# Kernel tuning notes

Hardware: AMD Instinct MI355X
Metric: run time of the kernel (lower is better)

The kernel has to match this reference:

```python
"""Hybrid bidirectional encoder trunk: DEPTH post-norm DeepNorm layers.

Token-mixing sub-layer: one combined input projection whose output columns are
partitioned into three parallel head groups that all read the same input:
  * Hyena order-2 gated long convolution (512 channels, 8 groups x 64): centred
    width-3 short conv on (v, x1, x2), bidirectional implicit filters of length
    SEQ from a Sin-FFN over sinusoidal position features times an exponential
    decay window, applied by FFT with zero padding to 2L;
  * differential attention (4 heads, q/k halves of dim 64, values of dim 128,
    rotary theta=10000 on the full q/k head dim, learned lambda, per-head RMS
    sub-norm, swept over 128-query blocks);
  * memory cross-attention (4 heads of dim 128) into 256 memory tokens.
Group outputs are concatenated (1536) and mapped by one output projection:
  x <- LayerNorm(alpha * x + mix(x)).
Channel sub-layer: gated MLP with a centred width-3 depthwise conv between the
up-projection and the SiLU gate:  x <- LayerNorm(alpha * x + ffn(x)).

Inputs: x (BATCH, SEQ, D_MODEL), mem (BATCH, 256, D_MODEL), per-layer weights
stacked on a leading DEPTH axis.  Output: (BATCH, SEQ, D_MODEL).
"""
import math
import jax
import jax.numpy as jnp
from jax import lax

D_MODEL = 1024
BATCH = 16
SEQ = 2048
DEPTH = 1

MEM_TOKENS = 256
HYENA_WIDTH = 512
HYENA_ORDER = 2
FILTER_EMB = 33
FILTER_HIDDEN = 64
FILTER_OUT_SCALE = 0.1
HYENA_TARGET = 1e-2
HYENA_FAST_DECAY_PCT = 0.3
HYENA_SLOW_DECAY_PCT = 1.5
HYENA_MIN_DECAY = math.log(HYENA_TARGET) / HYENA_FAST_DECAY_PCT
HYENA_MAX_DECAY = math.log(HYENA_TARGET) / HYENA_SLOW_DECAY_PCT
DIFF_HEADS = 4
DIFF_HEAD_DIM = 64
DIFF_WIDTH = DIFF_HEADS * 2 * DIFF_HEAD_DIM
MEM_HEADS = 4
MEM_HEAD_DIM = 128
MEM_WIDTH = MEM_HEADS * MEM_HEAD_DIM
MIX_WIDTH = HYENA_WIDTH + DIFF_WIDTH + MEM_WIDTH
IN_WIDTH = 3 * HYENA_WIDTH + 3 * DIFF_WIDTH + MEM_WIDTH
D_FF = 2816
SHORT_CONV = 3
ROPE_THETA = 10000.0
Q_BLOCK = 128
LN_EPS = 1e-5
RMS_EPS = 1e-5
DEEPNORM_ALPHA = (2.0 * DEPTH) ** 0.25
DEEPNORM_BETA = (8.0 * DEPTH) ** -0.25


def layer_norm(x, g, b):
    xf = x.astype(jnp.float32)
    mu = jnp.mean(xf, axis=-1, keepdims=True)
    xc = xf - mu
    var = jnp.mean(xc * xc, axis=-1, keepdims=True)
    return (xc * lax.rsqrt(var + LN_EPS) * g.astype(jnp.float32) + b.astype(jnp.float32)).astype(x.dtype)


def dwconv3(x, w, b):
    xp = jnp.pad(x, ((0, 0), (1, 1), (0, 0)))
    return xp[:, :-2] * w[0] + xp[:, 1:-1] * w[1] + xp[:, 2:] * w[2] + b


def rope_tables(seq_len, dim):
    inv_freq = ROPE_THETA ** (-jnp.arange(0, dim, 2, dtype=jnp.float32) / dim)
    ang = jnp.arange(seq_len, dtype=jnp.float32)[:, None] * inv_freq[None, :]
    ang = jnp.concatenate([ang, ang], axis=-1)
    return jnp.cos(ang), jnp.sin(ang)


def apply_rope(t, cos, sin):
    half = t.shape[-1] // 2
    tf = t.astype(jnp.float32)
    rot = jnp.concatenate([-tf[..., half:], tf[..., :half]], axis=-1)
    return (tf * cos + rot * sin).astype(t.dtype)


def hyena_filter_spectrum(seq_len, w1, b1, freq, w2, b2, w3):
    '''rfft of the bidirectional implicit filters laid out on 2L points: (L+1, ORDER, C).'''
    f32 = jnp.float32
    t = jnp.linspace(0.0, 1.0, seq_len, dtype=f32)[:, None]
    bands = (FILTER_EMB - 1) // 2
    fr = jnp.linspace(1e-4, bands - 1, bands, dtype=f32)[None, :]
    w = 2.0 * math.pi * jnp.arange(seq_len, dtype=f32)[:, None] / seq_len
    z = jnp.concatenate([t, jnp.cos(fr * w), -jnp.sin(fr * w)], axis=-1)
    freq = freq.astype(f32)
    h = jnp.sin(freq * (z @ w1.astype(f32) + b1.astype(f32)))
    h = jnp.sin(freq * (h @ w2.astype(f32) + b2.astype(f32)))
    h = h @ w3.astype(f32)
    deltas = jnp.abs(jnp.linspace(HYENA_MIN_DECAY, HYENA_MAX_DECAY, HYENA_WIDTH, dtype=f32))
    decay = jnp.exp(-t * deltas[None, :])
    h = h.reshape(seq_len, HYENA_ORDER, 2, HYENA_WIDTH) * decay[:, None, None, :]
    h_fwd, h_bwd = h[:, :, 0], h[:, :, 1]
    k = jnp.concatenate([h_fwd, jnp.zeros_like(h_fwd[:1]), h_bwd[:0:-1]], axis=0)
    return jnp.fft.rfft(k, axis=0)


def fft_long_conv(z, k_f, bias):
    L = z.shape[1]
    z_f = jnp.fft.rfft(z, n=2 * L, axis=1)
    y = jnp.fft.irfft(z_f * k_f[None], n=2 * L, axis=1)[:, :L]
    return y + z * bias


def hyena_mixer(u, conv_w, conv_b, k_f, bias):
    u = dwconv3(u, conv_w, conv_b).astype(jnp.float32)
    v, x1, x2 = jnp.split(u, 3, axis=-1)
    bias = bias.astype(jnp.float32)
    z = x1 * fft_long_conv(v, k_f[:, 0], bias[0])
    z = x2 * fft_long_conv(z, k_f[:, 1], bias[1])
    return z


def diff_attention(q, k, v, lam_params, subln_g, lambda_init):
    B, S = q.shape[0], q.shape[1]
    d = DIFF_HEAD_DIM
    cos, sin = rope_tables(S, d)
    q = apply_rope(jnp.transpose(q, (0, 2, 3, 1, 4)), cos, sin)
    k = apply_rope(jnp.transpose(k, (0, 2, 3, 1, 4)), cos, sin)
    v = jnp.transpose(v, (0, 2, 1, 3))
    lp = lam_params.astype(jnp.float32)
    lam = jnp.exp(jnp.sum(lp[0] * lp[1])) - jnp.exp(jnp.sum(lp[2] * lp[3])) + lambda_init
    scale = d ** -0.5
    n_blk = S // Q_BLOCK
    q_blocks = jnp.moveaxis(q.reshape(B, DIFF_HEADS, 2, n_blk, Q_BLOCK, d), 3, 0)

    def attend(q_blk):
        s = jnp.einsum('bhcqd,bhckd->bhcqk', q_blk, k).astype(jnp.float32) * scale
        p = jax.nn.softmax(s, axis=-1)
        a = p[:, :, 0] - lam * p[:, :, 1]
        return jnp.einsum('bhqk,bhke->bhqe', a.astype(v.dtype), v)

    o = lax.map(attend, q_blocks)
    o = jnp.moveaxis(o, 0, 2).reshape(B, DIFF_HEADS, S, 2 * d)
    of = o.astype(jnp.float32)
    of = of * lax.rsqrt(jnp.mean(of * of, axis=-1, keepdims=True) + RMS_EPS)
    of = of * subln_g.astype(jnp.float32) * (1.0 - lambda_init)
    return jnp.transpose(of, (0, 2, 1, 3)).reshape(B, S, DIFF_WIDTH).astype(v.dtype)


def memory_attention(q, mem, w_kv):
    B, S = q.shape[0], q.shape[1]
    M = mem.shape[1]
    q = q.reshape(B, S, MEM_HEADS, MEM_HEAD_DIM)
    kv = mem @ w_kv
    k, v = jnp.split(kv, 2, axis=-1)
    k = k.reshape(B, M, MEM_HEADS, MEM_HEAD_DIM)
    v = v.reshape(B, M, MEM_HEADS, MEM_HEAD_DIM)
    s = jnp.einsum('bshd,bmhd->bhsm', q, k).astype(jnp.float32) * (MEM_HEAD_DIM ** -0.5)
    p = jax.nn.softmax(s, axis=-1)
    o = jnp.einsum('bhsm,bmhd->bshd', p.astype(v.dtype), v)
    return o.reshape(B, S, MEM_WIDTH)


def setup_inputs(seed: int = 0) -> dict:
    key = jax.random.key(seed)
    ks = jax.random.split(key, 24)
    f32 = jnp.float32

    def nrm(k, shape, scale):
        return jax.random.normal(k, shape, f32) * scale

    L = DEPTH
    return {
        'x': nrm(ks[0], (BATCH, SEQ, D_MODEL), 1.0),
        'mem': nrm(ks[1], (BATCH, MEM_TOKENS, D_MODEL), 1.0),
        'w_in': nrm(ks[2], (L, D_MODEL, IN_WIDTH), D_MODEL ** -0.5),
        'hy_conv_w': nrm(ks[3], (L, SHORT_CONV, 3 * HYENA_WIDTH), SHORT_CONV ** -0.5),
        'hy_conv_b': nrm(ks[4], (L, 3 * HYENA_WIDTH), 0.02),
        'hy_w1': nrm(ks[5], (L, FILTER_EMB, FILTER_HIDDEN), FILTER_EMB ** -0.5),
        'hy_b1': nrm(ks[6], (L, FILTER_HIDDEN), 0.1),
        'hy_freq': 1.0 + nrm(ks[7], (L, FILTER_HIDDEN), 0.1),
        'hy_w2': nrm(ks[8], (L, FILTER_HIDDEN, FILTER_HIDDEN), FILTER_HIDDEN ** -0.5),
        'hy_b2': nrm(ks[9], (L, FILTER_HIDDEN), 0.1),
        'hy_w3': nrm(ks[10], (L, FILTER_HIDDEN, 2 * HYENA_ORDER * HYENA_WIDTH), FILTER_OUT_SCALE * FILTER_HIDDEN ** -0.5),
        'hy_bias': nrm(ks[11], (L, HYENA_ORDER, HYENA_WIDTH), 0.5),
        'diff_lambda': nrm(ks[12], (L, 4, DIFF_HEAD_DIM), 0.1),
        'diff_subln_g': 1.0 + nrm(ks[13], (L, 2 * DIFF_HEAD_DIM), 0.02),
        'mem_w_kv': nrm(ks[14], (L, D_MODEL, 2 * MEM_WIDTH), D_MODEL ** -0.5),
        'w_out': nrm(ks[15], (L, MIX_WIDTH, D_MODEL), DEEPNORM_BETA * MIX_WIDTH ** -0.5),
        'ln1_g': 1.0 + nrm(ks[16], (L, D_MODEL), 0.02),
        'ln1_b': nrm(ks[17], (L, D_MODEL), 0.02),
        'ffn_w_up': nrm(ks[18], (L, D_MODEL, 2 * D_FF), D_MODEL ** -0.5),
        'ffn_conv_w': nrm(ks[19], (L, SHORT_CONV, 2 * D_FF), SHORT_CONV ** -0.5),
        'ffn_conv_b': nrm(ks[20], (L, 2 * D_FF), 0.02),
        'ffn_w_down': nrm(ks[21], (L, D_FF, D_MODEL), DEEPNORM_BETA * D_FF ** -0.5),
        'ln2_g': 1.0 + nrm(ks[22], (L, D_MODEL), 0.02),
        'ln2_b': nrm(ks[23], (L, D_MODEL), 0.02),
    }


def reference(x, mem, w_in, hy_conv_w, hy_conv_b, hy_w1, hy_b1, hy_freq, hy_w2, hy_b2, hy_w3,
              hy_bias, diff_lambda, diff_subln_g, mem_w_kv, w_out, ln1_g, ln1_b,
              ffn_w_up, ffn_conv_w, ffn_conv_b, ffn_w_down, ln2_g, ln2_b):
    B, S = x.shape[0], x.shape[1]
    s1 = 3 * HYENA_WIDTH
    s2 = s1 + DIFF_WIDTH
    s3 = s2 + DIFF_WIDTH
    s4 = s3 + DIFF_WIDTH
    for l in range(DEPTH):
        lambda_init = 0.8 - 0.6 * math.exp(-0.3 * l)
        proj = x @ w_in[l]
        hy_u, dq, dk, dv, mq = jnp.split(proj, [s1, s2, s3, s4], axis=-1)
        k_f = hyena_filter_spectrum(S, hy_w1[l], hy_b1[l], hy_freq[l], hy_w2[l], hy_b2[l], hy_w3[l])
        y_h = hyena_mixer(hy_u, hy_conv_w[l], hy_conv_b[l], k_f, hy_bias[l]).astype(x.dtype)
        y_d = diff_attention(dq.reshape(B, S, DIFF_HEADS, 2, DIFF_HEAD_DIM),
                             dk.reshape(B, S, DIFF_HEADS, 2, DIFF_HEAD_DIM),
                             dv.reshape(B, S, DIFF_HEADS, 2 * DIFF_HEAD_DIM),
                             diff_lambda[l], diff_subln_g[l], lambda_init)
        y_m = memory_attention(mq, mem, mem_w_kv[l])
        mix = jnp.concatenate([y_h, y_d, y_m], axis=-1) @ w_out[l]
        x = layer_norm(DEEPNORM_ALPHA * x + mix, ln1_g[l], ln1_b[l])
        h = dwconv3(x @ ffn_w_up[l], ffn_conv_w[l], ffn_conv_b[l])
        g, u = jnp.split(h, 2, axis=-1)
        y = (jax.nn.silu(g) * u) @ ffn_w_down[l]
        x = layer_norm(DEEPNORM_ALPHA * x + y, ln2_g[l], ln2_b[l])
    return x
```

## Files before the change

### kernel.hip

```cpp
#include <hip/hip_runtime.h>
#include <hip/hip_cooperative_groups.h>
#include <cstdio>
#include <cstdint>
namespace cg = cooperative_groups;
#define LAS __attribute__((address_space(3)))
namespace pg8 {
#define PG8_LAS __attribute__((address_space(3)))
typedef unsigned short bf16_t;
typedef short bf16x8 __attribute__((ext_vector_type(8)));
typedef float f32x4 __attribute__((ext_vector_type(4)));
typedef unsigned u32x4 __attribute__((ext_vector_type(4)));
constexpr int BM = 256, BK = 64, HALF = 128, HTB = HALF * BK * 2  , STAGE_BYTES = 8 * HTB, NXCD = 8, WGM = 8;

__host__ __device__ __forceinline__ int lds_byte(int r, int c) { const int st = (r >> 4) * 2 + (c >> 5), rr = r & 15, cc = c & 31, ob = rr * 64 + cc * 2; return st * 1024 + (ob ^ (((ob >> 9) & 1) << 5)); }
__host__ __device__ __forceinline__ void stage_rc(int b, int& R, int& C) { const int st = b / 1024, sb = b % 1024, swz = sb ^ (((sb >> 9) & 1) << 5); R = (st >> 1) * 16 + swz / 64; C = (st & 1) * 32 + (swz % 64) / 2; }
__host__ __device__ __forceinline__ int perm32(int rho) { const int n = rho >> 4, i = rho & 15; return 8 * (i >> 2) + 4 * n + (i & 3); }

struct Unit { int pm, pn; };
struct Gemm { const bf16_t* A; const bf16_t* Bt; int M, N, K; };

struct StaticOrder {
    int nM, nN, nwg, G, c;
    __host__ __device__ void init(int M, int N, int G_, int c_) { nM = M / BM; nN = N / BM; nwg = nM * nN; G = G_; c = c_; }
    __host__ __device__ bool next(int i, Unit& u) const {
// ... 219 lines not shown
    const int base = (tid / S) * 8 * S + (tid % S);
#pragma unroll
    for (int k = 0; k < 8; ++k) X[padi(base + S * k)] = v[k];
}
#ifndef FFT_HOST
template <int S> FFT_FN void twid_fill(fftbuf_t TW, int tid) {
    constexpr int P = (S == 512) ? 0 : (S == 64) ? 1 : 2;
    const int j = tid % S; const float rev = (float)j * (1.0f / (8.0f * S));
    const cplx w1 = mk2(cos2pi(rev), -sin2pi(rev)), w2 = cmul(w1, w1), w4 = cmul(w2, w2);
    TW[(3 * P + 0) * 512 + tid] = w1; TW[(3 * P + 1) * 512 + tid] = w2; TW[(3 * P + 2) * 512 + tid] = w4;
}
template <int S, bool INV> FFT_FN void twidL(cplx (&v)[8], fftbuf_t TW, int tid) {
    constexpr int P = (S == 512) ? 0 : (S == 64) ? 1 : 2;
    cplx w1 = TW[(3 * P + 0) * 512 + tid], w2 = TW[(3 * P + 1) * 512 + tid], w4 = TW[(3 * P + 2) * 512 + tid];
    if (INV) { w1.y = -w1.y; w2.y = -w2.y; w4.y = -w4.y; }
    const cplx w3 = cmul(w2, w1), w5 = cmul(w4, w1), w6 = cmul(w4, w2), w7 = cmul(w4, w3);
    v[1] = cmul(v[1], w1); v[2] = cmul(v[2], w2); v[3] = cmul(v[3], w3); v[4] = cmul(v[4], w4);
    v[5] = cmul(v[5], w5); v[6] = cmul(v[6], w6); v[7] = cmul(v[7], w7);
}
FFT_FN void fft_fwdL(fftbuf_t X, fftbuf_t TW, int tid, cplx (&v)[8]) {
    dft8<false>(v); twidL<512, false>(v, TW, tid); st8<512>(X, tid, v); FFT_SYNC();
    ld8<64>(X, tid, v); dft8<false>(v); twidL<64, false>(v, TW, tid); st8<64>(X, tid, v); FFT_SYNC();
    ld8<8>(X, tid, v); dft8<false>(v); twidL<8, false>(v, TW, tid); st8<8>(X, tid, v); FFT_SYNC();
    ld8<1>(X, tid, v); dft8<false>(v);
}
FFT_FN void fft_invL(fftbuf_t X, fftbuf_t TW, int tid, cplx (&v)[8]) {
    dft8<true>(v); st8<1>(X, tid, v); FFT_SYNC();
    ld8<8>(X, tid, v); twidL<8, true>(v, TW, tid); dft8<true>(v); st8<8>(X, tid, v); FFT_SYNC();
    ld8<64>(X, tid, v); twidL<64, true>(v, TW, tid); dft8<true>(v); st8<64>(X, tid, v); FFT_SYNC();
    ld8<512>(X, tid, v); twidL<512, true>(v, TW, tid); dft8<true>(v);
}
FFT_FN void fft_fwd(fftbuf_t X, int tid, cplx (&v)[8]) {
    dft8<false>(v); twid<512, false>(v, tid); st8<512>(X, tid, v); FFT_SYNC();
    ld8<64>(X, tid, v); dft8<false>(v); twid<64, false>(v, tid); st8<64>(X, tid, v); FFT_SYNC();
    ld8<8>(X, tid, v); dft8<false>(v); twid<8, false>(v, tid); st8<8>(X, tid, v); FFT_SYNC();
    ld8<1>(X, tid, v); dft8<false>(v);
}
FFT_FN void fft_inv(fftbuf_t X, int tid, cplx (&v)[8]) {
    dft8<true>(v); st8<1>(X, tid, v); FFT_SYNC();
    ld8<8>(X, tid, v); twid<8, true>(v, tid); dft8<true>(v); st8<8>(X, tid, v); FFT_SYNC();
    ld8<64>(X, tid, v); twid<64, true>(v, tid); dft8<true>(v); st8<64>(X, tid, v); FFT_SYNC();
    ld8<512>(X, tid, v); twid<512, true>(v, tid); dft8<true>(v);
}
#endif

struct OneUnit { int pm, pn; bool on;
    __device__ __forceinline__ bool next(int i, pg8::Unit& u) const { if (!on || i > 0) return false; u.pm = pm; u.pn = pn; return true; }
    __device__ __forceinline__ void a_ready(const pg8::Unit&) const {}
    __device__ __forceinline__ void done(const pg8::Unit&) const {}
    __device__ __forceinline__ long a_off(const pg8::Unit& u, size_t tstep) const { return (long)((size_t)u.pm * tstep); }
    __device__ __forceinline__ int lda(int K) const { return K; }
    __device__ __forceinline__ size_t kstep_a() const { return 128; } };

struct EpiB {
    static constexpr bool PERM = true, AFTER_DRAIN = false;
    bf16_t* O; int ldc;
    __device__ __forceinline__ void operator()(const f32x4 (&acc)[2][2][4][2], const pg8::Unit& u, int wr, int wc, int fr, int fq) const {
        const int row0 = u.pm * 256 + wr * 64 + fr, col0 = u.pn * 256 + wc * 32 + 8 * fq;
#pragma unroll
        for (int ai = 0; ai < 2; ++ai)
#pragma unroll
            for (int m = 0; m < 4; ++m) { bf16_t* rowp = O + (size_t)(row0 + ai * 128 + m * 16) * ldc + col0;
#pragma unroll
                for (int bj = 0; bj < 2; ++bj) { const f32x4 v0 = acc[ai][bj][m][0], v1 = acc[ai][bj][m][1];
                    u32x4 w; w.x = pk2(v0[0], v0[1]); w.y = pk2(v0[2], v0[3]); w.z = pk2(v1[0], v1[1]); w.w = pk2(v1[2], v1[3]);
                    *(u32x4*)(rowp + bj * 128) = w; } }
    }
};
struct EpiRope {
    static constexpr bool PERM = true, AFTER_DRAIN = false;
    bf16_t* O; const float2* rope;
    __device__ __forceinline__ void operator()(const f32x4 (&acc)[2][2][4][2], const pg8::Unit& u, int wr, int wc, int fr, int fq) const {
        const int row0 = u.pm * 256 + wr * 64 + fr, col0 = u.pn * 256 + wc * 32 + 8 * fq;
        const bool rot = u.pn < 4;
#pragma unroll
        for (int ai = 0; ai < 2; ++ai)
#pragma unroll
            for (int m = 0; m < 4; ++m) { const int row = row0 + ai * 128 + m * 16; bf16_t* rowp = O + (size_t)row * MIXW + col0;
#pragma unroll
                for (int bj = 0; bj < 2; ++bj) { f32x4 v0 = acc[ai][bj][m][0], v1 = acc[ai][bj][m][1];
                    if (rot) { const int pos = row & (SEQ - 1), i0 = ((col0 + bj * 128) & 63) >> 1;
                        const f32x4* rp = (const f32x4*)(rope + pos * 32 + i0); const f32x4 r0 = rp[0], r1 = rp[1];
                        f32x4 o0, o1;
                        o0[0] = v0[0] * r0[0] - v0[1] * r0[1]; o0[1] = v0[1] * r0[0] + v0[0] * r0[1];
                        o0[2] = v0[2] * r0[2] - v0[3] * r0[3]; o0[3] = v0[3] * r0[2] + v0[2] * r0[3];
                        o1[0] = v1[0] * r1[0] - v1[1] * r1[1]; o1[1] = v1[1] * r1[0] + v1[0] * r1[1];
                        o1[2] = v1[2] * r1[2] - v1[3] * r1[3]; o1[3] = v1[3] * r1[2] + v1[2] * r1[3];
                        v0 = o0; v1 = o1; }
                    u32x4 w; w.x = pk2(v0[0], v0[1]); w.y = pk2(v0[2], v0[3]); w.z = pk2(v1[0], v1[1]); w.w = pk2(v1[2], v1[3]);
                    *(u32x4*)(rowp + bj * 128) = w; } }
    }
};
constexpr int XCH_OFF = 131072 + 1024;
__device__ __forceinline__ void stat_put(LAS cplx* ST, int rowl, int wc, int fq, float s1, float s2, bool first) {
    s1 += __shfl_xor(s1, 16); s2 += __shfl_xor(s2, 16); s1 += __shfl_xor(s1, 32); s2 += __shfl_xor(s2, 32);
    if (fq == 0) { LAS cplx* p = ST + rowl * 4 + wc; cplx v; v.x = s1; v.y = s2; if (!first) { const cplx o = *p; v.x += o.x; v.y += o.y; } *p = v; }
}
struct EpiRes {
    static constexpr bool PERM = false, AFTER_DRAIN = false;
    const float* X; float* O; LAS unsigned char* lds; mutable int ecnt;
    __device__ __forceinline__ void operator()(const f32x4 (&acc)[2][2][4][2], const pg8::Unit& u, int wr, int wc, int fr, int fq) const {
        const int row0 = u.pm * 256 + wr * 64 + fr, col0 = u.pn * 256 + wc * 32 + 4 * fq;
        LAS cplx* ST = (LAS cplx*)(lds + XCH_OFF) + (ecnt & 1) * 1024; const bool first = true; ++ecnt;
#pragma unroll
        for (int ai = 0; ai < 2; ++ai) {
            f32x4 xv[4][2][2];
#pragma unroll
            for (int m = 0; m < 4; ++m)
#pragma unroll
                for (int bj = 0; bj < 2; ++bj)
#pragma unroll
                    for (int n = 0; n < 2; ++n) xv[m][bj][n] = *(const f32x4*)(X + (size_t)(row0 + ai * 128 + m * 16) * DM + col0 + bj * 128 + 16 * n);
            asm volatile("" ::: "memory");
#pragma unroll
            for (int m = 0; m < 4; ++m) { float s1 = 0.f, s2 = 0.f;
#pragma unroll
                for (int bj = 0; bj < 2; ++bj)
#pragma unroll
                    for (int n = 0; n < 2; ++n) { const f32x4 o = acc[ai][bj][m][n] + xv[m][bj][n] * ALPHA;
                        *(f32x4*)(O + (size_t)(row0 + ai * 128 + m * 16) * DM + col0 + bj * 128 + 16 * n) = o;
                        s1 += (o[0] + o[1]) + (o[2] + o[3]); s2 += (o[0] * o[0] + o[1] * o[1]) + (o[2] * o[2] + o[3] * o[3]); }
                stat_put(ST, ai * 128 + wr * 64 + m * 16 + fr, wc, fq, s1, s2, first); }
        }
    }
};
struct EpiRes2 {
    static constexpr bool PERM = false, AFTER_DRAIN = false;
    const float* R; float* O; const float2* stat; const float* g; const float* b; LAS unsigned char* lds; mutable int ecnt;
    __device__ __forceinline__ void operator()(const f32x4 (&acc)[2][2][4][2], const pg8::Unit& u, int wr, int wc, int fr, int fq) const {
        const int row0 = u.pm * 256 + wr * 64 + fr, col0 = u.pn * 256 + wc * 32 + 4 * fq;
        LAS cplx* ST = (LAS cplx*)(lds + XCH_OFF) + (ecnt & 1) * 1024; const bool first = true; ++ecnt;
#pragma unroll
        for (int ai = 0; ai < 2; ++ai)
#pragma unroll
            for (int bj = 0; bj < 2; ++bj) {
                f32x4 rv[4][2], gv[2], bv[2]; float2 st[4];
#pragma unroll
                for (int m = 0; m < 4; ++m) { const int row = row0 + ai * 128 + m * 16; st[m] = stat[row];
#pragma unroll
                    for (int n = 0; n < 2; ++n) rv[m][n] = *(const f32x4*)(R + (size_t)row * DM + col0 + bj * 128 + 16 * n); }
#pragma unroll
                for (int n = 0; n < 2; ++n) { gv[n] = *(const f32x4*)(g + col0 + bj * 128 + 16 * n); bv[n] = *(const f32x4*)(b + col0 + bj * 128 + 16 * n); }
                asm volatile("" ::: "memory");
#pragma unroll
                for (int m = 0; m < 4; ++m) { float s1 = 0.f, s2 = 0.f;
#pragma unroll
                    for (int n = 0; n < 2; ++n) { const f32x4 x1 = (rv[m][n] - st[m].x) * st[m].y * gv[n] + bv[n]; const f32x4 o = acc[ai][bj][m][n] + x1 * ALPHA;
                        *(f32x4*)(O + (size_t)(row0 + ai * 128 + m * 16) * DM + col0 + bj * 128 + 16 * n) = o;
                        s1 += (o[0] + o[1]) + (o[2] + o[3]); s2 += (o[0] * o[0] + o[1] * o[1]) + (o[2] * o[2] + o[3] * o[3]); }
                    stat_put(ST, ai * 128 + wr * 64 + m * 16 + fr, wc, fq, s1, s2, first && bj == 0); }
            }
    }
};
struct PairOrder : pg8::StaticOrder {
    bool pair;
    __device__ __forceinline__ static int vcu_of(int c) { return (c & 7) * 32 + (c >> 3); }
    __device__ __forceinline__ bool next(int i, pg8::Unit& u) const {
        if (!pair) return pg8::StaticOrder::next(i, u);
        if (i > 1) return false;
        const int v = vcu_of(c); u.pm = 2 * (v >> 2) + i; u.pn = v & 3; return true; }
};
struct KbOrder : pg8::StaticOrder {
    __device__ __forceinline__ int lda(int) const { return 64; }
    __device__ __forceinline__ size_t kstep_a() const { return (size_t)NT * 64 * 2; }
};
struct PairKb : PairOrder {
    __device__ __forceinline__ int lda(int) const { return 64; }
    __device__ __forceinline__ size_t kstep_a() const { return (size_t)NT * 64 * 2; }
};
struct RevOrder : pg8::StaticOrder {
    __device__ __forceinline__ bool next(int i, pg8::Unit& u) const { const int rounds = (nwg + G - 1) / G; if (i >= rounds) return false; return pg8::StaticOrder::next(rounds - 1 - i, u); }
};
constexpr int CWL_OFF = 131072 + 1024 + 8192;
struct FfnOrder : pg8::StaticOrder {
    const float* cw; const float* cb; LAS unsigned char* lds; mutable int cnt;
    __device__ __forceinline__ long a_off(const pg8::Unit& u, size_t) const { return ((long)u.pm * 254 - 1) * (long)(DM * 2); }
    __device__ __forceinline__ void a_ready(const pg8::Unit& u) const {
        const int tid = threadIdx.x, w = __builtin_amdgcn_readfirstlane(tid >> 6), lane = tid & 63, buf = cnt & 1; ++cnt;
        const float* src = (w < 3) ? cw + (size_t)w * (2 * DFF) : (w < 6) ? cw + (size_t)(w - 3) * (2 * DFF) + DFF : (w == 6) ? cb : cb + DFF;
        src += u.pn * 128 + lane * 4;
        if (lane < 32) __builtin_amdgcn_global_load_lds((const unsigned*)src, (LAS unsigned*)(lds + CWL_OFF + buf * 4096 + w * 512), 16, 0, 0);
    }
};
constexpr int FFN_MT = 130;
__device__ __forceinline__ float dpp_ror1(float v)  { return __int_as_float(__builtin_amdgcn_update_dpp(0, __float_as_int(v), 0x121, 0xF, 0xF, false)); }
__device__ __forceinline__ float dpp_ror15(float v) { return __int_as_float(__builtin_amdgcn_update_dpp(0, __float_as_int(v), 0x12F, 0xF, 0xF, false)); }
struct EpiFfn {
    static constexpr bool PERM = true, AFTER_DRAIN = false;
    bf16_t* ACT; LAS unsigned char* lds; mutable int ecnt;
    __device__ __forceinline__ void operator()(const f32x4 (&acc)[2][2][4][2], const pg8::Unit& u, int wr, int wc, int fr, int fq) const {
        LAS float* XC = (LAS float*)(lds + XCH_OFF);
        const LAS float* WL = (const LAS float*)(lds + CWL_OFF + (ecnt & 1) * 4096); ++ecnt;
        const int colw = wc * 32 + 8 * fq;
        if (fr == 0 || fr == 15) {
            const int edge = (fr == 15) ? 1 : 0, m = (fr == 15) ? 3 : 0;
#pragma unroll
            for (int ai = 0; ai < 2; ++ai)
#pragma unroll
                for (int bj = 0; bj < 2; ++bj)
#pragma unroll
                    for (int n = 0; n < 2; ++n) { const f32x4 v = (m == 0) ? acc[ai][bj][0][n] : acc[ai][bj][3][n];
                        *(LAS f32x4*)(XC + ((ai * 2 + wr) * 2 + edge) * 256 + bj * 128 + colw + 4 * n) = v; }
        }
        asm volatile("s_waitcnt lgkmcnt(0)" ::: "memory"); __builtin_amdgcn_s_barrier(); asm volatile("" ::: "memory");
        const int slot0 = wr * 64 + fr, row_base = u.pm * 254 - 1;
#pragma unroll
        for (int bj = 0; bj < 2; ++bj) {
            const int gc = (u.pn * 256 + bj * 128 + colw) >> 1;
            const LAS float* wl = WL + ((bj * 128 + colw) >> 1);
            f32x4 wg[3], wu[3];
#pragma unroll
            for (int j = 0; j < 3; ++j) { wg[j] = *(const LAS f32x4*)(wl + j * 128); wu[j] = *(const LAS f32x4*)(wl + (3 + j) * 128); }
            const f32x4 bg = *(const LAS f32x4*)(wl + 6 * 128), bu = *(const LAS f32x4*)(wl + 7 * 128);
#pragma unroll
            for (int ai = 0; ai < 2; ++ai) {
                const int gidx = ai * 2 + wr;
                f32x4 pe[2], ne[2];
#pragma unroll
                for (int n = 0; n < 2; ++n) {
                    pe[n] = (gidx > 0) ? *(const LAS f32x4*)(XC + (((gidx - 1) * 2) + 1) * 256 + bj * 128 + colw + 4 * n) : (f32x4){0.f, 0.f, 0.f, 0.f};
                    ne[n] = (gidx < 3) ? *(const LAS f32x4*)(XC + (((gidx + 1) * 2) + 0) * 256 + bj * 128 + colw + 4 * n) : (f32x4){0.f, 0.f, 0.f, 0.f}; }
#pragma unroll
                for (int m = 0; m < 4; ++m) {
                    const int slot = ai * 128 + slot0 + m * 16, row = row_base + slot, t = row & (SEQ - 1);
                    f32x4 hv[2];
#pragma unroll
                    for (int n = 0; n < 2; ++n) {
                        const f32x4 cur = acc[ai][bj][m][n], prv = acc[ai][bj][m == 0 ? 0 : m - 1][n], nxt = acc[ai][bj][m == 3 ? 3 : m + 1][n];
                        f32x4 up, dn;
#pragma unroll
                        for (int e = 0; e < 4; ++e) { up[e] = dpp_ror1(fr == 15 ? prv[e] : cur[e]); dn[e] = dpp_ror15(fr == 0 ? nxt[e] : cur[e]); }
                        if (m == 0 && fr == 0) up = pe[n];
                        if (m == 3 && fr == 15) dn = ne[n];
                        if (t == 0) up = (f32x4){0.f, 0.f, 0.f, 0.f};
                        if (t == SEQ - 1) dn = (f32x4){0.f, 0.f, 0.f, 0.f};
                        const f32x4 w0 = n ? wu[0] : wg[0], w1 = n ? wu[1] : wg[1], w2 = n ? wu[2] : wg[2], bb = n ? bu : bg;
                        hv[n] = w0 * up + w1 * cur + w2 * dn + bb; }
                    if (slot >= 1 && slot <= 254 && row < NT) {
                        float o[4];
#pragma unroll
                        for (int e = 0; e < 4; ++e) { const float g = hv[0][e]; o[e] = g * __builtin_amdgcn_rcpf(1.0f + __expf(-g)) * hv[1][e]; }
                        u32x2 w; w.x = pk2(o[0], o[1]); w.y = pk2(o[2], o[3]);
                        *(u32x2*)(ACT + ((size_t)(gc >> 6) * NT + row) * 64 + (gc & 63)) = w; }
                }
            }
        }
    }
};

__device__ __forceinline__ int win_row(int n) {
    if (n < 1536) return 1536 + n;
    if (n < 2560) { const int q = n - 1536, blk = q >> 6, d = q & 63; return blk * 64 + 2 * (d & 31) + (d >> 5); }
    if (n < 3072) return 512 + n;
    return n - 2048;
}
template <int MODE> __device__ __forceinline__ void p0_transpose_item(const float* W, int K, int N, bf16_t* WT, LAS float* scr, int item, int lane) {
    const int nblk = N / 32, kb = item / nblk, nb = item % nblk, k0 = 64 * kb, n0 = 32 * nb;
    f32x4 q[8];
#pragma unroll
    for (int i = 0; i < 8; ++i) q[i] = *(const f32x4*)(W + (size_t)(k0 + 8 * i + (lane >> 3)) * N + n0 + 4 * (lane & 7));
#pragma unroll
    for (int i = 0; i < 8; ++i) { LAS float* d = scr + (8 * i + (lane >> 3)) * 33 + 4 * (lane & 7); d[0] = q[i][0]; d[1] = q[i][1]; d[2] = q[i][2]; d[3] = q[i][3]; }
    LDS_WAIT(); asm volatile("" ::: "memory");
    const int c = lane & 7;
#pragma unroll
    for (int j = 0; j < 4; ++j) { const int n = (lane >> 3) + 8 * j; const LAS float* s = scr + (8 * c) * 33 + n;
        u32x4 o; o.x = pk2(s[0 * 33], s[1 * 33]); o.y = pk2(s[2 * 33], s[3 * 33]); o.z = pk2(s[4 * 33], s[5 * 33]); o.w = pk2(s[6 * 33], s[7 * 33]);
        const int nn = n0 + n; const int dr = (MODE == 1) ? win_row(nn) : (MODE == 2) ? ((nn < DFF) ? ((nn >> 2) * 8 + (nn & 3)) : (((nn - DFF) >> 2) * 8 + 4 + ((nn - DFF) & 3))) : nn;
        *(u32x4*)(WT + (size_t)dr * K + k0 + 8 * c) = o; }
    LDS_WAIT(); asm volatile("" ::: "memory");
}
__device__ __forceinline__ void cvt_rows(const float* src, bf16_t* dst, size_t n8, int gw, int ngw, int lane) {
    const size_t stride = (size_t)ngw * 64;
    for (size_t i = (size_t)gw * 64 + lane; i < n8; i += 4 * stride) {
        f32x4 a[4], c[4];
#pragma unroll
        for (int u = 0; u < 4; ++u) { const size_t k = i + u * stride; if (k < n8) { a[u] = ((const f32x4*)src)[2 * k]; c[u] = ((const f32x4*)src)[2 * k + 1]; } }
#pragma unroll
        for (int u = 0; u < 4; ++u) { const size_t k = i + u * stride; if (k < n8) {
            u32x4 w; w.x = pk2(a[u][0], a[u][1]); w.y = pk2(a[u][2], a[u][3]); w.z = pk2(c[u][0], c[u][1]); w.w = pk2(c[u][2], c[u][3]);
            ((u32x4*)dst)[k] = w; } }
    }
}
__device__ __forceinline__ void p0_filter_item(const LAS float* w1, const float* b1, const float* fq, const LAS float* w2, const float* b2, const float* w3, float* HTD, int item, int lane) {
    const int t0 = 2 * (item >> 2), ih = item & 3; float h2v[2], tl[2];
    const float fql = fq[lane], b1l = b1[lane], b2l = b2[lane];
#pragma unroll
    for (int tt = 0; tt < 2; ++tt) { const int t = t0 + tt; tl[tt] = (float)t * (1.0f / 2047.0f);
        const float w = 6.283185307179586f * (float)t / 2048.0f;
        float zk = 0.f;
        if (lane == 0) zk = tl[tt];
        else if (lane <= 16) { const float fr = 1e-4f + (float)(lane - 1) * ((15.0f - 1e-4f) / 15.0f); zk = cosf(fr * w); }
        else if (lane <= 32) { const float fr = 1e-4f + (float)(lane - 17) * ((15.0f - 1e-4f) / 15.0f); zk = -sinf(fr * w); }
        float a = b1l;
#pragma unroll 11
        for (int k = 0; k < 33; ++k) a += __shfl(zk, k) * w1[k * 64 + lane];
        const float h1 = sinf(fql * a);
        float a2 = b2l;
#pragma unroll 16
        for (int k = 0; k < 64; ++k) a2 += __shfl(h1, k) * w2[k * 64 + lane];
        h2v[tt] = sinf(fql * a2); }
    const float dmin = -15.350567286626973f, dmax = -3.0701134573253946f;
    float acc0[8], acc1[8];
#pragma unroll
    for (int i = 0; i < 8; ++i) { acc0[i] = 0.f; acc1[i] = 0.f; }
#pragma unroll 8
// ... 284 lines not shown
    }
}

#define XB_TMO      128
#define XB_XCNT(j)  (256  + 64 * (j))
#define XB_XSUB(j)  (1280 + 64 * (j))
#define XB_XGEN(j)  (2304 + 64 * (j))
#define XB_TOP      3328
#define XB_TOPGEN   3392
#define XCD_BAR_WORDS 3456
#define XB_SPIN_CAP (1u << 18)

__device__ __forceinline__ unsigned xb_ld(unsigned* p)              { return __hip_atomic_load(p, __ATOMIC_RELAXED, __HIP_MEMORY_SCOPE_AGENT); }
__device__ __forceinline__ unsigned xb_add(unsigned* p, unsigned v) { return __hip_atomic_fetch_add(p, v, __ATOMIC_RELAXED, __HIP_MEMORY_SCOPE_AGENT); }
__device__ __forceinline__ unsigned xb_xcc_id() { return (unsigned)__builtin_amdgcn_s_getreg((3 << 11) | 20) & 0xFu; }
#define XB_SPIN(cond, bar) do { unsigned _sp = 0; while (cond) { __builtin_amdgcn_s_sleep(1); \
    if ((++_sp & 255u) == 0u) { if (xb_ld(&(bar)[XB_TMO])) break; if (_sp > XB_SPIN_CAP) { atomicAdd(&(bar)[XB_TMO], 1u); break; } } } } while (0)

struct XcdBarrier {
    unsigned* bar; unsigned x;
    volatile LAS unsigned* st;
};

__device__ __forceinline__ XcdBarrier xcd_barrier_post(unsigned* bar, volatile LAS unsigned* st) {
    XcdBarrier b; b.bar = bar; b.x = xb_xcc_id(); b.st = st;
    if (threadIdx.x == 0) (void)xb_add(&bar[XB_XCNT(b.x)], 1u);
    return b;
}
__device__ __forceinline__ void xcd_barrier_complete(unsigned* bar, unsigned x, unsigned& nloc, unsigned& nx) {
    const unsigned G = gridDim.x * gridDim.y * gridDim.z;
    unsigned sum, cnt, mine, sp = 0u;
    for (;;) {
        sum = 0u; cnt = 0u; mine = 0u;
#pragma unroll
        for (unsigned j = 0; j < 16; ++j) { const unsigned c = xb_ld(&bar[XB_XCNT(j)]); sum += c; cnt += (c > 0u) ? 1u : 0u; mine = (j == x) ? c : mine; }
        if (sum == G) break;
        __builtin_amdgcn_s_sleep(1);
        if ((++sp & 255u) == 0u) { if (xb_ld(&bar[XB_TMO])) break; if (sp > XB_SPIN_CAP) { atomicAdd(&bar[XB_TMO], 1u); break; } }
    }
    nloc = mine > 0u ? mine : 1u; nx = cnt > 0u ? cnt : 1u;
}

__device__ __forceinline__ void xcd_barrier(const XcdBarrier& b) {
    asm volatile("s_waitcnt vmcnt(0)" ::: "memory");
    __syncthreads();
    if (threadIdx.x == 0) {
        unsigned* bar = b.bar;
        __builtin_amdgcn_s_waitcnt(0);
        unsigned nloc = b.st[0], nx = b.st[1];
        if (nloc == 0u) { xcd_barrier_complete(bar, b.x, nloc, nx); b.st[0] = nloc; b.st[1] = nx; }
        const unsigned old = xb_add(&bar[XB_XSUB(b.x)], 1u);
        const unsigned gen = old / nloc;
        if (old + 1u == (gen + 1u) * nloc) {
            __builtin_amdgcn_fence(__ATOMIC_RELEASE, "agent");
            asm volatile("s_waitcnt vmcnt(0)" ::: "memory");
            const unsigned og = xb_add(&bar[XB_TOP], 1u);
            const unsigned tg = og / nx;
            if (og + 1u == (tg + 1u) * nx) xb_add(&bar[XB_TOPGEN], 1u);
            else XB_SPIN(xb_ld(&bar[XB_TOPGEN]) == tg, bar);
            __builtin_amdgcn_fence(__ATOMIC_ACQUIRE, "agent");
            xb_add(&bar[XB_XGEN(b.x)], 1u);
            asm volatile("s_waitcnt vmcnt(0)" ::: "memory");
        } else {
            XB_SPIN(xb_ld(&bar[XB_XGEN(b.x)]) == gen, bar);
            __builtin_amdgcn_fence(__ATOMIC_ACQUIRE, "agent");
            asm volatile("s_waitcnt vmcnt(0)" ::: "memory");
        }
    }
    __syncthreads();
}

template <int MODE> __device__ __forceinline__ void panel_finish(LAS unsigned char* lds, float* io, bf16_t* x1b, float2* stat, const float* g, const float* b, unsigned long long* XG, unsigned* CNT, int cu, int tid) {
    const int v = PairOrder::vcu_of(cu), q = v >> 2, j = v & 3, lane = tid & 63, wave = tid >> 6;
    LAS cplx* ST = (LAS cplx*)(lds + XCH_OFF); LAS cplx* MR = (LAS cplx*)lds;
    asm volatile("s_waitcnt lgkmcnt(0)" ::: "memory"); __syncthreads();
    const int ui = tid >> 8, rowl = tid & 255;
    float m1, m2;
    { const cplx a0 = ST[tid * 4 + 0], a1 = ST[tid * 4 + 1], a2 = ST[tid * 4 + 2], a3 = ST[tid * 4 + 3];
      m1 = (a0.x + a1.x) + (a2.x + a3.x); m2 = (a0.y + a1.y) + (a2.y + a3.y);
      __hip_atomic_store(XG + (size_t)((2 * q + ui) * 4 + j) * 256 + rowl, ((unsigned long long)__float_as_uint(m2) << 32) | __float_as_uint(m1), __ATOMIC_RELAXED, __HIP_MEMORY_SCOPE_AGENT); }
    asm volatile("s_waitcnt vmcnt(0)" ::: "memory");
    __syncthreads();
    if (tid == 0) {
        (void)__hip_atomic_fetch_add(CNT + (2 * q) * 16, 1u, __ATOMIC_RELAXED, __HIP_MEMORY_SCOPE_AGENT);
        (void)__hip_atomic_fetch_add(CNT + (2 * q + 1) * 16, 1u, __ATOMIC_RELAXED, __HIP_MEMORY_SCOPE_AGENT);
        unsigned sp = 0;
        while (__hip_atomic_load(CNT + (2 * q) * 16, __ATOMIC_RELAXED, __HIP_MEMORY_SCOPE_AGENT) < 4u || __hip_atomic_load(CNT + (2 * q + 1) * 16, __ATOMIC_RELAXED, __HIP_MEMORY_SCOPE_AGENT) < 4u) {
            __builtin_amdgcn_s_sleep(1); if (++sp > (1u << 22)) break; }
        __builtin_amdgcn_fence(__ATOMIC_ACQUIRE, "agent");
        asm volatile("s_waitcnt vmcnt(0)" ::: "memory");
    }
    __syncthreads();
    { float t1 = m1, t2 = m2;
#pragma unroll
      for (int jj = 1; jj < 4; ++jj) { const unsigned long long w = __hip_atomic_load(XG + (size_t)((2 * q + ui) * 4 + ((j + jj) & 3)) * 256 + rowl, __ATOMIC_RELAXED, __HIP_MEMORY_SCOPE_AGENT);
          t1 += __uint_as_float((unsigned)w); t2 += __uint_as_float((unsigned)(w >> 32)); }
      const float mean = t1 * (1.0f / DM), var = fmaxf(t2 * (1.0f / DM) - mean * mean, 0.f), rstd = rsqrtf(var + LN_EPS);
      cplx mr; mr.x = mean; mr.y = rstd; MR[tid] = mr;
      if (MODE == 1 && j == 0) { float2 sv; sv.x = mean; sv.y = rstd; stat[(2 * q + ui) * 256 + rowl] = sv; } }
    __syncthreads();
    const int cbase = j * 256 + lane * 4;
    const f32x4 g0 = *(const f32x4*)(g + cbase), b0 = *(const f32x4*)(b + cbase);
#pragma unroll 1
    for (int it = 0; it < 8; ++it) {
        const int u2 = it >> 2, rb = (it & 3) * 8; const size_t rbase = (size_t)((2 * q + u2) * 256 + wave * 32 + rb);
        f32x4 x0[8];
#pragma unroll
        for (int i = 0; i < 8; ++i) x0[i] = *(const f32x4*)(io + (rbase + i) * DM + cbase);
        asm volatile("" ::: "memory");
#pragma unroll
        for (int i = 0; i < 8; ++i) { const cplx mr = MR[u2 * 256 + wave * 32 + rb + i];
            const f32x4 y0 = (x0[i] - mr.x) * mr.y * g0 + b0;
            if (MODE == 1) { u32x2 w0; w0.x = pk2(y0[0], y0[1]); w0.y = pk2(y0[2], y0[3]); *(u32x2*)(x1b + (rbase + i) * DM + cbase) = w0; }
            else *(f32x4*)(io + (rbase + i) * DM + cbase) = y0; }
    }
}

#ifndef PH_MASK
#define PH_MASK 0xFFFFFF
#endif
#define PH(k) ((PH_MASK >> (k)) & 1)
#ifndef G5ORDER
#define G5ORDER KbOrder
#endif
#ifndef REP_P0
#define REP_P0 1
#endif
#ifndef REP_G1
#define REP_G1 1
#endif
#ifndef REP_DIFF
#define REP_DIFF 1
#endif
#ifndef REP_HY
#define REP_HY 1
#endif
#ifndef REP_MEM
#define REP_MEM 1
#endif
#ifndef REP_G3
#define REP_G3 1
#endif
#ifndef REP_G4
#define REP_G4 1
#endif
#ifndef REP_LN1
#define REP_LN1 1
#endif
struct Args { const float* in[24]; float* out; unsigned char* ws; };
__global__ void __launch_bounds__(NTHR, 2) hybrid_fwd(Args a) {
    extern __shared__ __attribute__((aligned(16))) unsigned char smem[];
    LAS unsigned char* lds = (LAS unsigned char*)smem;
    cg::grid_group grid = cg::this_grid();
    volatile LAS unsigned* bst = (volatile LAS unsigned*)(lds + 131072 + 64);
    if (threadIdx.x < 2) bst[threadIdx.x] = 0u;
    __syncthreads();
    const XcdBarrier bar = xcd_barrier_post((unsigned*)(a.ws + WS_BAR), bst);
    const int G = gridDim.x;
#define NEWPHASE() int tid_ = threadIdx.x, cu_ = blockIdx.x; asm volatile("" : "+v"(tid_)); asm volatile("" : "+s"(cu_)); const int tid = tid_, cu = cu_; (void)tid; (void)cu;
    unsigned char* ws = a.ws;
    bf16_t* WALL = (bf16_t*)(ws + WS_WALL); bf16_t* XB = (bf16_t*)(ws + WS_XB); bf16_t* MEMB = (bf16_t*)(ws + WS_MEMB); bf16_t* WKV = (bf16_t*)(ws + WS_WKV);
    bf16_t* QKM = (bf16_t*)(ws + WS_QKM); bf16_t* HT = (bf16_t*)(ws + WS_HT); bf16_t* KMEM = (bf16_t*)(ws + WS_KMEM); bf16_t* VMT = (bf16_t*)(ws + WS_VMT);
    float2* KF = (float2*)(ws + WS_KF); bf16_t* MIX = (bf16_t*)(ws + WS_MIX); float2* STAT = (float2*)(ws + WS_STAT);
    bf16_t* X1B = (bf16_t*)(ws + WS_X1B); bf16_t* HH = (bf16_t*)(ws + WS_HH); bf16_t* ACT = (bf16_t*)(ws + WS_ACT);

    for (int rep = 0; rep < REP_P0; ++rep) { NEWPHASE(); if (PH(0)) p0_prep(a.in, ws, lds, tid); }
    if (a.ws == nullptr) grid.sync();
    xcd_barrier(bar);

    for (int rep = 0; rep < REP_G1; ++rep) {
    if (PH(1)) { NEWPHASE(); pg8::Gemm g{XB, WALL, NT, 1536, DM}; pg8::StaticOrder S; S.init(g.M, g.N, G, cu);
      EpiRope E{QKM, (const float2*)(ws + WS_ROPE)};
      pg8::gemm_phase<EpiRope, pg8::StaticOrder, true, true>(lds, g, S, E); }
    if (PH(2)) { NEWPHASE(); pg8::Gemm g{WALL + (size_t)1536 * DM, XB, 2048, NT, DM}; pg8::StaticOrder S; S.init(g.M, g.N, G, cu);
      EpiB E{HT, NT};
      pg8::gemm_phase<EpiB, pg8::StaticOrder, true, true>(lds, g, S, E); }
    }
    if (PH(3)) { NEWPHASE(); const bool isK = cu < 32, on = cu < 64; const int c2 = cu - 32;
      pg8::Gemm g; EpiB E; OneUnit S;
      if (isK) { g = pg8::Gemm{MEMB, WKV, NMT, 512, DM}; E = EpiB{KMEM, 512}; S = OneUnit{cu >> 1, cu & 1, on}; }
      else { g = pg8::Gemm{WKV + (size_t)512 * DM, MEMB, 512, NMT, DM}; E = EpiB{VMT, NMT}; S = OneUnit{(c2 >> 4) & 1, c2 & 15, on}; }
      pg8::gemm_phase<EpiB, OneUnit, false, true>(lds, g, S, E);
      __syncthreads();
      if (!on) for (int it = cu - 64; it < 1024; it += G - 64) filter_fft_item((const float*)(ws + WS_HTD), KF, lds, it, tid); }
    xcd_barrier(bar);

    { NEWPHASE(); const int xcd = cu & 7, j = cu >> 3;
      float lam;
      { const float* lp = a.in[12]; const int l6 = tid & 63; float s01 = lp[l6] * lp[64 + l6], s23 = lp[128 + l6] * lp[192 + l6];
#pragma unroll
        for (int o = 1; o < 64; o <<= 1) { s01 += __shfl_xor(s01, o); s23 += __shfl_xor(s23, o); }
        lam = expf(s01) - expf(s23) + 0.2f; }
      if (PH(4)) for (int i = 0; i < 4 * REP_DIFF; ++i) {
          const int bh = ((i & 3) * 8 + xcd) * 2 + (j >> 4), qblk = j & 15, b = bh >> 2, hd = bh & 3;
          const size_t tok0 = (size_t)b * SEQ;
          attn_unit<2>(lds, QKM + (tok0 + qblk * 128) * MIXW + hd * 128, MIXW, QKM + tok0 * MIXW + 512 + hd * 128, MIXW,
                       HT + (size_t)(1536 + hd * 128) * NT + tok0, NT, SEQ, 0.125f * 1.4426950408889634f,
                       MIX + (tok0 + qblk * 128) * MIXW + 512 + hd * 128, MIXW, lam, a.in[13], tid); }
      if (PH(5)) for (int i = 0; i < 2 * REP_MEM; ++i) {
          const int bh = ((i & 1) * 8 + xcd) * 4 + (j >> 3), qblk = j & 7, b = bh >> 2, hd = bh & 3;
          const size_t tok0 = (size_t)b * SEQ;
          attn_unit<1>(lds, QKM + (tok0 + qblk * 256) * MIXW + 1024 + hd * 128, MIXW, KMEM + (size_t)b * MEMT * 512 + hd * 128, 512,
                       VMT + (size_t)(hd * 128) * NMT + b * MEMT, NMT, MEMT, 0.08838834764831845f * 1.4426950408889634f,
                       MIX + (tok0 + qblk * 256) * MIXW + 1024 + hd * 128, MIXW, 0.f, nullptr, tid); }
      if (PH(6)) for (int i = 0; i < 2 * REP_HY; ++i) {
          const int cgp = ((i & 1) * 8 + xcd) * 4 + (j >> 3), bp = j & 7;
          hyena_item(HT, KF, a.in[3], a.in[4], a.in[11], MIX, lds, bp, cgp, tid); } }
    xcd_barrier(bar);

#ifdef REP_SYNC
    for (int rep = 0; rep < REP_SYNC; ++rep) xcd_barrier(bar);
#endif
    const bool pair = (G == 256);
    if (PH(7)) { NEWPHASE(); pg8::Gemm g{MIX, (const bf16_t*)(ws + WS_WOUT), NT, DM, MIXW}; PairOrder S; S.init(g.M, g.N, G, cu); S.pair = pair;
      EpiRes E{a.in[0], a.out, lds, 0};
      pg8::gemm_phase<EpiRes, PairOrder, true, true>(lds, g, S, E);
      if (pair) panel_finish<1>(lds, a.out, X1B, STAT, a.in[16], a.in[17], (unsigned long long*)(ws + WS_XG), (unsigned*)(ws + WS_CNT), cu, tid); }
    xcd_barrier(bar);
    if (!pair) { { NEWPHASE(); ln_rows<true>(a.out, X1B, STAT, a.in[16], a.in[17], tid); } xcd_barrier(bar); }
    for (int rep = 0; rep < REP_G4; ++rep) if (PH(9)) { NEWPHASE(); pg8::Gemm g{X1B, (const bf16_t*)(ws + WS_WUP), FFN_MT * 256, 2 * DFF, DM}; FfnOrder S; S.init(g.M, g.N, G, cu); S.cw = a.in[19]; S.cb = a.in[20]; S.lds = lds; S.cnt = 0;
      EpiFfn E{ACT, lds, 0};
      pg8::gemm_phase<EpiFfn, FfnOrder, true, true>(lds, g, S, E); }
    xcd_barrier(bar);
    if (PH(11)) { NEWPHASE(); pg8::Gemm g{ACT, (const bf16_t*)(ws + WS_WDN), NT, DM, DFF}; PairKb S; S.init(g.M, g.N, G, cu); S.pair = pair;
      EpiRes2 E{a.out, a.out, STAT, a.in[16], a.in[17], lds, 0};
      pg8::gemm_phase<EpiRes2, PairKb, true, true>(lds, g, S, E);
      if (pair) panel_finish<2>(lds, a.out, nullptr, nullptr, a.in[22], a.in[23], (unsigned long long*)(ws + WS_XG) + 128 * 4 * 256, (unsigned*)(ws + WS_CNT) + 128 * 16, cu, tid); }
    if (!pair) { xcd_barrier(bar); { NEWPHASE(); ln_rows<false>(a.out, nullptr, nullptr, a.in[22], a.in[23], tid); } }
}

extern "C" void kernel_launch(void* const* d_in, const int* in_sizes, int n_in, void* d_out, int out_size, void* d_ws, size_t ws_size, hipStream_t stream) {
    static int grid = 0;
    if (grid == 0) {
        if (n_in != 24 || out_size != NT * DM || ws_size < WS_END) { fprintf(stderr, "kernel_launch: unexpected shapes (n_in %d, out %d, ws %zu)\n", n_in, out_size, ws_size); grid = -1; return; }
        int dev = 0, cus = 0, per_cu = 0;
        hipGetDevice(&dev); hipDeviceGetAttribute(&cus, hipDeviceAttributeMultiprocessorCount, dev);
        if (hipFuncSetAttribute((const void*)hybrid_fwd, hipFuncAttributeMaxDynamicSharedMemorySize, LDS_BYTES) != hipSuccess) { fprintf(stderr, "kernel_launch: hipFuncSetAttribute failed\n"); grid = -1; return; }
        if (hipOccupancyMaxActiveBlocksPerMultiprocessor(&per_cu, (const void*)hybrid_fwd, NTHR, LDS_BYTES) != hipSuccess || per_cu < 1) { fprintf(stderr, "kernel_launch: occupancy query says %d\n", per_cu); per_cu = 1; }
        (void)hipGetLastError();
        grid = cus * per_cu;
        fprintf(stderr, "kernel_launch: grid %d (cus %d x %d)\n", grid, cus, per_cu);
    }
    if (grid < 0) return;
    if (hipMemsetAsync((char*)d_ws + WS_BAR, 0, 32768, stream) != hipSuccess) { fprintf(stderr, "kernel_launch: memset failed\n"); return; }
    Args a{};
    for (int i = 0; i < 24; ++i) a.in[i] = (const float*)d_in[i];
    a.out = (float*)d_out; a.ws = (unsigned char*)d_ws;
    void* args[] = {&a};
    const hipError_t e = hipLaunchCooperativeKernel((const void*)hybrid_fwd, dim3(grid), dim3(NTHR), args, LDS_BYTES, stream);
    if (e != hipSuccess) fprintf(stderr, "kernel_launch: cooperative launch failed: %s (grid %d)\n", hipGetErrorString(e), grid);
}
```

Measured before the change: 1.643 ms.

## Fuse residual LayerNorm into out-proj and down-proj GEMM epilogues per unit

On the 256-block path, each GEMM tile unit now runs as its own pass with an in-register epilogue. The epilogue adds the scaled residual, computes row statistics, and exchanges partial sums across the four column tiles of a row panel through global atomics and a spin-wait counter. It then applies LayerNorm directly, writing float and bf16 outputs. This replaces the paired GEMM with a separate panel_finish step, aiming to cut the extra read and write of the pre-norm activations. The risks are spin-wait stalls between co-resident blocks and higher register pressure from keeping the accumulators live.

Result: no change. 1.631 ms (-0.7%).

```diff
diff --git a/kernel.hip b/kernel.hip
--- a/kernel.hip
+++ b/kernel.hip
@@ -395,6 +395,70 @@
             }
     }
 };
+template <int MODE> struct EpiLn {
+    static constexpr bool PERM = false, AFTER_DRAIN = true;
+    const float* RES; float* OF; bf16_t* OB; const float* g; const float* b; unsigned long long* XG; unsigned* CNT;
+    __device__ __forceinline__ void operator()(const f32x4 (&)[2][2][4][2], const pg8::Unit&, int, int, int, int) const {}
+    __device__ __forceinline__ void fused(f32x4 (&acc)[2][2][4][2], const pg8::Unit& u, int wr, int wc, int fr, int fq, LAS unsigned char* lds, int wid, int lane) const {
+        const int tid = wid * 64 + lane, row0 = u.pm * 256 + wr * 64 + fr, col0 = u.pn * 256 + wc * 32 + 4 * fq;
+        LAS cplx* ST = (LAS cplx*)(lds + XCH_OFF); LAS cplx* MR = (LAS cplx*)(lds + XCH_OFF + 8192);
+#pragma unroll
+        for (int ai = 0; ai < 2; ++ai) {
+            f32x4 xv[4][2][2];
+#pragma unroll
+            for (int m = 0; m < 4; ++m)
+#pragma unroll
+                for (int bj = 0; bj < 2; ++bj)
+#pragma unroll
+                    for (int n = 0; n < 2; ++n) xv[m][bj][n] = *(const f32x4*)(RES + (size_t)(row0 + ai * 128 + m * 16) * DM + col0 + bj * 128 + 16 * n);
+#pragma unroll
+            for (int m = 0; m < 4; ++m) { float s1 = 0.f, s2 = 0.f;
+#pragma unroll
+                for (int bj = 0; bj < 2; ++bj)
+#pragma unroll
+                    for (int n = 0; n < 2; ++n) { const f32x4 o = acc[ai][bj][m][n] + xv[m][bj][n] * ALPHA; acc[ai][bj][m][n] = o;
+                        s1 += (o[0] + o[1]) + (o[2] + o[3]); s2 += (o[0] * o[0] + o[1] * o[1]) + (o[2] * o[2] + o[3] * o[3]); }
+                stat_put(ST, ai * 128 + wr * 64 + m * 16 + fr, wc, fq, s1, s2, true); }
+        }
+        asm volatile("s_waitcnt lgkmcnt(0)" ::: "memory"); __syncthreads();
+        float m1 = 0.f, m2 = 0.f;
+        if (tid < 256) { const cplx a0 = ST[tid * 4 + 0], a1 = ST[tid * 4 + 1], a2 = ST[tid * 4 + 2], a3 = ST[tid * 4 + 3];
+            m1 = (a0.x + a1.x) + (a2.x + a3.x); m2 = (a0.y + a1.y) + (a2.y + a3.y);
+            __hip_atomic_store(XG + (size_t)(u.pm * 4 + u.pn) * 256 + tid, ((unsigned long long)__float_as_uint(m2) << 32) | __float_as_uint(m1), __ATOMIC_RELAXED, __HIP_MEMORY_SCOPE_AGENT); }
+        asm volatile("s_waitcnt vmcnt(0)" ::: "memory");
+        __syncthreads();
+        if (tid == 0) {
+            (void)__hip_atomic_fetch_add(CNT + u.pm * 16, 1u, __ATOMIC_RELAXED, __HIP_MEMORY_SCOPE_AGENT);
+            unsigned sp = 0;
+            while (__hip_atomic_load(CNT + u.pm * 16, __ATOMIC_RELAXED, __HIP_MEMORY_SCOPE_AGENT) < 4u) { __builtin_amdgcn_s_sleep(1); if (++sp > (1u << 22)) break; }
+            __builtin_amdgcn_fence(__ATOMIC_ACQUIRE, "agent");
+            asm volatile("s_waitcnt vmcnt(0)" ::: "memory");
+        }
+        __syncthreads();
+        if (tid < 256) { float t1 = m1, t2 = m2;
+#pragma unroll
+            for (int jj = 1; jj < 4; ++jj) { const unsigned long long w = __hip_atomic_load(XG + (size_t)(u.pm * 4 + ((u.pn + jj) & 3)) * 256 + tid, __ATOMIC_RELAXED, __HIP_MEMORY_SCOPE_AGENT);
+                t1 += __uint_as_float((unsigned)w); t2 += __uint_as_float((unsigned)(w >> 32)); }
+            const float mean = t1 * (1.0f / DM), var = fmaxf(t2 * (1.0f / DM) - mean * mean, 0.f);
+            cplx mr; mr.x = mean; mr.y = rsqrtf(var + LN_EPS); MR[tid] = mr; }
+        __syncthreads();
+#pragma unroll
+        for (int bj = 0; bj < 2; ++bj)
+#pragma unroll
+            for (int n = 0; n < 2; ++n) { const int c = col0 + bj * 128 + 16 * n; const f32x4 gv = *(const f32x4*)(g + c), bv = *(const f32x4*)(b + c);
+#pragma unroll
+                for (int ai = 0; ai < 2; ++ai)
+#pragma unroll
+                    for (int m = 0; m < 4; ++m) { const int rl = ai * 128 + wr * 64 + m * 16 + fr; const cplx mr = MR[rl];
+                        const f32x4 y = (acc[ai][bj][m][n] - mr.x) * mr.y * gv + bv; const size_t off = (size_t)(u.pm * 256 + rl) * DM + c;
+                        *(f32x4*)(OF + off) = y;
+                        if (MODE == 1) { u32x2 w; w.x = pk2(y[0], y[1]); w.y = pk2(y[2], y[3]); *(u32x2*)(OB + off) = w; } } }
+    }
+};
+struct OneUnitKb : OneUnit {
+    __device__ __forceinline__ int lda(int) const { return 64; }
+    __device__ __forceinline__ size_t kstep_a() const { return (size_t)NT * 64 * 2; }
+};
 struct PairOrder : pg8::StaticOrder {
     bool pair;
     __device__ __forceinline__ static int vcu_of(int c) { return (c & 7) * 32 + (c >> 3); }
@@ -985,7 +1049,7 @@
     extern __shared__ __attribute__((aligned(16))) unsigned char smem[];
     LAS unsigned char* lds = (LAS unsigned char*)smem;
     cg::grid_group grid = cg::this_grid();
-    volatile LAS unsigned* bst = (volatile LAS unsigned*)(lds + 131072 + 64);
+    volatile LAS unsigned* bst = (volatile LAS unsigned*)(lds + LDS_BYTES - 64);
     if (threadIdx.x < 2) bst[threadIdx.x] = 0u;
     __syncthreads();
     const XcdBarrier bar = xcd_barrier_post((unsigned*)(a.ws + WS_BAR), bst);
@@ -1045,21 +1109,36 @@
     for (int rep = 0; rep < REP_SYNC; ++rep) xcd_barrier(bar);
 #endif
     const bool pair = (G == 256);
-    if (PH(7)) { NEWPHASE(); pg8::Gemm g{MIX, (const bf16_t*)(ws + WS_WOUT), NT, DM, MIXW}; PairOrder S; S.init(g.M, g.N, G, cu); S.pair = pair;
-      EpiRes E{a.in[0], a.out, lds, 0};
-      pg8::gemm_phase<EpiRes, PairOrder, true, true>(lds, g, S, E);
-      if (pair) panel_finish<1>(lds, a.out, X1B, STAT, a.in[16], a.in[17], (unsigned long long*)(ws + WS_XG), (unsigned*)(ws + WS_CNT), cu, tid); }
-    xcd_barrier(bar);
-    if (!pair) { { NEWPHASE(); ln_rows<true>(a.out, X1B, STAT, a.in[16], a.in[17], tid); } xcd_barrier(bar); }
+    if (pair) {
+        if (PH(7)) for (int pass = 0; pass < 2; ++pass) { NEWPHASE(); const int v = PairOrder::vcu_of(cu);
+            pg8::Gemm g{MIX, (const bf16_t*)(ws + WS_WOUT), NT, DM, MIXW}; OneUnit S{2 * (v >> 2) + pass, v & 3, true};
+            EpiLn<1> E{a.in[0], a.out, X1B, a.in[16], a.in[17], (unsigned long long*)(ws + WS_XG), (unsigned*)(ws + WS_CNT)};
+            pg8::gemm_phase<EpiLn<1>, OneUnit, false, true>(lds, g, S, E); }
+        xcd_barrier(bar);
+    } else {
+        { NEWPHASE(); pg8::Gemm g{MIX, (const bf16_t*)(ws + WS_WOUT), NT, DM, MIXW}; pg8::StaticOrder S; S.init(g.M, g.N, G, cu);
+          EpiRes E{a.in[0], a.out, lds, 0};
+          pg8::gemm_phase<EpiRes, pg8::StaticOrder, true, true>(lds, g, S, E); }
+        xcd_barrier(bar);
+        { NEWPHASE(); ln_rows<true>(a.out, X1B, STAT, a.in[16], a.in[17], tid); }
+        xcd_barrier(bar);
+    }
     for (int rep = 0; rep < REP_G4; ++rep) if (PH(9)) { NEWPHASE(); pg8::Gemm g{X1B, (const bf16_t*)(ws + WS_WUP), FFN_MT * 256, 2 * DFF, DM}; FfnOrder S; S.init(g.M, g.N, G, cu); S.cw = a.in[19]; S.cb = a.in[20]; S.lds = lds; S.cnt = 0;
       EpiFfn E{ACT, lds, 0};
       pg8::gemm_phase<EpiFfn, FfnOrder, true, true>(lds, g, S, E); }
     xcd_barrier(bar);
-    if (PH(11)) { NEWPHASE(); pg8::Gemm g{ACT, (const bf16_t*)(ws + WS_WDN), NT, DM, DFF}; PairKb S; S.init(g.M, g.N, G, cu); S.pair = pair;
-      EpiRes2 E{a.out, a.out, STAT, a.in[16], a.in[17], lds, 0};
-      pg8::gemm_phase<EpiRes2, PairKb, true, true>(lds, g, S, E);
-      if (pair) panel_finish<2>(lds, a.out, nullptr, nullptr, a.in[22], a.in[23], (unsigned long long*)(ws + WS_XG) + 128 * 4 * 256, (unsigned*)(ws + WS_CNT) + 128 * 16, cu, tid); }
-    if (!pair) { xcd_barrier(bar); { NEWPHASE(); ln_rows<false>(a.out, nullptr, nullptr, a.in[22], a.in[23], tid); } }
+    if (pair) {
+        if (PH(11)) for (int pass = 0; pass < 2; ++pass) { NEWPHASE(); const int v = PairOrder::vcu_of(cu);
+            pg8::Gemm g{ACT, (const bf16_t*)(ws + WS_WDN), NT, DM, DFF}; OneUnitKb S; S.pm = 2 * (v >> 2) + pass; S.pn = v & 3; S.on = true;
+            EpiLn<2> E{a.out, a.out, nullptr, a.in[22], a.in[23], (unsigned long long*)(ws + WS_XG) + 128 * 4 * 256, (unsigned*)(ws + WS_CNT) + 128 * 16};
+            pg8::gemm_phase<EpiLn<2>, OneUnitKb, false, true>(lds, g, S, E); }
+    } else {
+        { NEWPHASE(); pg8::Gemm g{ACT, (const bf16_t*)(ws + WS_WDN), NT, DM, DFF}; KbOrder S; S.init(g.M, g.N, G, cu);
+          EpiRes2 E{a.out, a.out, STAT, a.in[16], a.in[17], lds, 0};
+          pg8::gemm_phase<EpiRes2, KbOrder, true, true>(lds, g, S, E); }
+        xcd_barrier(bar);
+        { NEWPHASE(); ln_rows<false>(a.out, nullptr, nullptr, a.in[22], a.in[23], tid); }
+    }
 }
 
 extern "C" void kernel_launch(void* const* d_in, const int* in_sizes, int n_in, void* d_out, int out_size, void* d_ws, size_t ws_size, hipStream_t stream) {
```
